# Optimization experiments

Measured on AMD Instinct MI355X. Metric: run time of the kernel, lower is better.

## Reference

```python
"""Hybrid streaming encoder trunk: DEPTH layers, one inference step serving two request groups with shared weights.

Each layer (pre-RMSNorm, plain residual adds):
  1. parallel head-group mixer: one combined input projection D_MODEL -> [B_gate | C_gate | V | U];
     group A (short gated conv, 512 channels): yA = B_gate * causal_dwconv3(C_gate * V)
     group B (S5 diagonal SSM, 32 groups x 16 channels, one 64-dim complex state per group):
        h_t = Abar h_{t-1} + Bbar u_t (lax.associative_scan), y = Re(C h) + D u, y = gelu(y) * sigmoid(gelu(y) W_glu)
     per-group RMSNorm, concat [yA | yB], one output projection.
  2. memory cross-attention (4 heads, head dim 256) into 256 memory tokens (K/V from RMSNorm(mem)).
  3. squared-ReLU MLP (hidden 4*D_MODEL).
Final RMSNorm.

Inputs:
  x_prompt (BATCH, SEQ, D_MODEL), x_sample (DEC_BATCH, DEC_SEQ, D_MODEL), mem_prompt (BATCH, 256, D_MODEL)
  state_conv   (DEPTH, DEC_BATCH, 2, 512)           last 2 conv-input rows (C_gate*V)
  state_ssm_re (DEPTH, DEC_BATCH, 32, 64)           real part of S5 state
  state_ssm_im (DEPTH, DEC_BATCH, 32, 64)           imaginary part of S5 state
  cache_mem_k  (DEPTH, DEC_BATCH, 256, 4, 256)      memory keys
  cache_mem_v  (DEPTH, DEC_BATCH, 256, 4, 256)      memory values
  followed by the per-layer stacked weights.
Output tuple:
  (y_prompt (BATCH, SEQ, D_MODEL),
   y_sample (DEC_BATCH, DEC_SEQ, D_MODEL),
   new_conv_prompt   (DEPTH, BATCH, 2, 512),
   new_ssm_re_prompt (DEPTH, BATCH, 32, 64),
   new_ssm_im_prompt (DEPTH, BATCH, 32, 64),
   new_mem_k_prompt  (DEPTH, BATCH, 256, 4, 256),
   new_mem_v_prompt  (DEPTH, BATCH, 256, 4, 256),
   new_conv_sample   (DEPTH, DEC_BATCH, 2, 512),
   new_ssm_re_sample (DEPTH, DEC_BATCH, 32, 64),
   new_ssm_im_sample (DEPTH, DEC_BATCH, 32, 64))
"""
import math
import jax, jax.numpy as jnp
from jax import lax

D_MODEL = 1024
BATCH = 32
SEQ = 2048
DEPTH = 2
DEC_BATCH = 16
DEC_SEQ = 64

MIX_WIDTH = D_MODEL
CONV_CH = MIX_WIDTH // 2
SSM_WIDTH = MIX_WIDTH - CONV_CH
CONV_K = 3
SSM_GROUP = 16
SSM_GROUPS = SSM_WIDTH // SSM_GROUP
SSM_STATE = 64
IN_PROJ_WIDTH = 3 * CONV_CH + SSM_WIDTH
N_MEM = 256
MEM_HEADS = 4
MEM_HEAD_DIM = D_MODEL // MEM_HEADS
D_FF = 4 * D_MODEL
EPS = 1e-6
DT_MIN = 1e-3
DT_MAX = 1e-1
A_RE_MAX = -1e-4


def _rmsnorm(x, g):
    x32 = x.astype(jnp.float32)
    inv = lax.rsqrt(jnp.mean(x32 * x32, axis=-1, keepdims=True) + EPS)
    return (x32 * inv * g.astype(jnp.float32)).astype(x.dtype)


def _short_conv(b_gate, c_gate, v, conv_state, conv_w):
    xin = c_gate * v
    s = xin.shape[1]
    xp = jnp.concatenate([conv_state.astype(xin.dtype), xin], axis=1)
    out = conv_w[0] * xp[:, 0:s]
    for k in range(1, CONV_K):
        out = out + conv_w[k] * xp[:, k:k + s]
    return b_gate * out, xp[:, -(CONV_K - 1):]


def _lin_combine(e1, e2):
    a1, b1 = e1
    a2, b2 = e2
    return (a1 * a2, a2 * b1 + b2)


def _s5(u, h0_re, h0_im, a_re, a_im, log_dt, b_re, b_im, c_re, c_im, d_skip, w_glu):
    f32 = jnp.float32
    bsz, s, _ = u.shape
    u32 = u.astype(f32).reshape(bsz, s, SSM_GROUPS, SSM_GROUP)
    lam = lax.complex(jnp.minimum(a_re.astype(f32), A_RE_MAX), a_im.astype(f32))
    dt = jnp.exp(log_dt.astype(f32))[:, None]
    a_bar = jnp.exp(lam * dt)
    b_mat = lax.complex(b_re.astype(f32), b_im.astype(f32))
    b_bar = ((a_bar - 1.0) / lam)[:, :, None] * b_mat
    bu = jnp.einsum('bsgh,gph->bsgp', u32.astype(jnp.complex64), b_bar)
    h0 = lax.complex(h0_re.astype(f32), h0_im.astype(f32))
    bu = bu.at[:, 0].add(a_bar * h0)
    a_el = jnp.broadcast_to(a_bar, (1, s) + a_bar.shape)
    _, h = lax.associative_scan(_lin_combine, (a_el, bu), axis=1)
    c_mat = lax.complex(c_re.astype(f32), c_im.astype(f32))
    y = jnp.real(jnp.einsum('bsgp,ghp->bsgh', h, c_mat)) + d_skip.astype(f32).reshape(SSM_GROUPS, SSM_GROUP) * u32
    y = jax.nn.gelu(y.reshape(bsz, s, SSM_WIDTH))
    y = y * jax.nn.sigmoid(y @ w_glu.astype(f32))
    h_last = h[:, -1]
    return (y.astype(u.dtype), jnp.real(h_last).astype(h0_re.dtype), jnp.imag(h_last).astype(h0_re.dtype))


def _mem_kv(mem, g_mem, w_k, w_v):
    b, m, _ = mem.shape
    mn = _rmsnorm(mem, g_mem)
    k = (mn @ w_k).reshape(b, m, MEM_HEADS, MEM_HEAD_DIM)
    v = (mn @ w_v).reshape(b, m, MEM_HEADS, MEM_HEAD_DIM)
    return k, v


def _mem_attend(xn, mem_k, mem_v, w_q, w_o):
    b, s, _ = xn.shape
    q = (xn @ w_q).reshape(b, s, MEM_HEADS, MEM_HEAD_DIM)
    scores = jnp.einsum('bshd,bmhd->bhsm', q, mem_k).astype(jnp.float32) / math.sqrt(MEM_HEAD_DIM)
    probs = jax.nn.softmax(scores, axis=-1).astype(xn.dtype)
    o = jnp.einsum('bhsm,bmhd->bshd', probs, mem_v).reshape(b, s, D_MODEL)
    return o @ w_o


def _layer(x, mem_k, mem_v, conv_state, h_re, h_im,
           g_mix, w_in, conv_w, a_re, a_im, log_dt, b_re, b_im, c_re, c_im, d_skip, w_glu,
           g_grp_a, g_grp_b, w_out, g_xattn, w_q, w_o, g_mlp, w_up, w_down):
    xn = _rmsnorm(x, g_mix)
    proj = xn @ w_in
    b_gate, c_gate, v, u = jnp.split(proj, [CONV_CH, 2 * CONV_CH, 3 * CONV_CH], axis=-1)
    y_a, new_conv = _short_conv(b_gate, c_gate, v, conv_state, conv_w)
    y_b, new_re, new_im = _s5(u, h_re, h_im, a_re, a_im, log_dt, b_re, b_im, c_re, c_im, d_skip, w_glu)
    y = jnp.concatenate([_rmsnorm(y_a, g_grp_a), _rmsnorm(y_b, g_grp_b)], axis=-1)
    x = x + y @ w_out
    x = x + _mem_attend(_rmsnorm(x, g_xattn), mem_k, mem_v, w_q, w_o)
    hdn = jnp.square(jax.nn.relu(_rmsnorm(x, g_mlp) @ w_up))
    x = x + hdn @ w_down
    return x, new_conv, new_re, new_im


def setup_inputs(seed: int = 0) -> dict:
    key = jax.random.key(seed)
    ks = jax.random.split(key, 40)
    f32 = jnp.float32

    def nrm(k, shape, fan_in):
        return jax.random.normal(k, shape, f32) * fan_in ** -0.5

    def gain(k, shape):
        return 1.0 + 0.02 * jax.random.normal(k, shape, f32)

    L, G, P, H = DEPTH, SSM_GROUPS, SSM_STATE, SSM_GROUP
    a_im_base = jnp.pi * jnp.arange(P, dtype=f32)
    return {
        "x_prompt": jax.random.normal(ks[0], (BATCH, SEQ, D_MODEL), f32),
        "x_sample": jax.random.normal(ks[1], (DEC_BATCH, DEC_SEQ, D_MODEL), f32),
        "mem_prompt": jax.random.normal(ks[2], (BATCH, N_MEM, D_MODEL), f32),
        "state_conv": jax.random.normal(ks[3], (L, DEC_BATCH, CONV_K - 1, CONV_CH), f32),
        "state_ssm_re": 0.5 * jax.random.normal(ks[4], (L, DEC_BATCH, G, P), f32),
        "state_ssm_im": 0.5 * jax.random.normal(ks[5], (L, DEC_BATCH, G, P), f32),
        "cache_mem_k": jax.random.normal(ks[6], (L, DEC_BATCH, N_MEM, MEM_HEADS, MEM_HEAD_DIM), f32),
        "cache_mem_v": jax.random.normal(ks[7], (L, DEC_BATCH, N_MEM, MEM_HEADS, MEM_HEAD_DIM), f32),
        "g_mix": gain(ks[8], (L, D_MODEL)),
        "w_in": nrm(ks[9], (L, D_MODEL, IN_PROJ_WIDTH), D_MODEL),
        "conv_w": nrm(ks[10], (L, CONV_K, CONV_CH), CONV_K),
        "ssm_a_re": -0.5 + 0.01 * jax.random.normal(ks[11], (L, G, P), f32),
        "ssm_a_im": a_im_base + 0.01 * jax.random.normal(ks[12], (L, G, P), f32),
        "ssm_log_dt": jax.random.uniform(ks[13], (L, G), f32, math.log(DT_MIN), math.log(DT_MAX)),
        "ssm_b_re": nrm(ks[14], (L, G, P, H), 2 * H),
        "ssm_b_im": nrm(ks[15], (L, G, P, H), 2 * H),
        "ssm_c_re": nrm(ks[16], (L, G, H, P), 2 * P),
        "ssm_c_im": nrm(ks[17], (L, G, H, P), 2 * P),
        "ssm_d": jax.random.normal(ks[18], (L, SSM_WIDTH), f32),
        "w_glu": nrm(ks[19], (L, SSM_WIDTH, SSM_WIDTH), SSM_WIDTH),
        "g_grp_a": gain(ks[20], (L, CONV_CH)),
        "g_grp_b": gain(ks[21], (L, SSM_WIDTH)),
        "w_out": nrm(ks[22], (L, MIX_WIDTH, D_MODEL), MIX_WIDTH),
        "g_xattn": gain(ks[23], (L, D_MODEL)),
        "g_mem": gain(ks[24], (L, D_MODEL)),
        "w_q": nrm(ks[25], (L, D_MODEL, D_MODEL), D_MODEL),
        "w_k": nrm(ks[26], (L, D_MODEL, D_MODEL), D_MODEL),
        "w_v": nrm(ks[27], (L, D_MODEL, D_MODEL), D_MODEL),
        "w_o": nrm(ks[28], (L, D_MODEL, D_MODEL), D_MODEL),
        "g_mlp": gain(ks[29], (L, D_MODEL)),
        "w_up": nrm(ks[30], (L, D_MODEL, D_FF), D_MODEL),
        "w_down": nrm(ks[31], (L, D_FF, D_MODEL), D_FF),
        "g_final": gain(ks[32], (D_MODEL,)),
    }


def reference(x_prompt, x_sample, mem_prompt, state_conv, state_ssm_re, state_ssm_im,
              cache_mem_k, cache_mem_v,
              g_mix, w_in, conv_w, ssm_a_re, ssm_a_im, ssm_log_dt, ssm_b_re, ssm_b_im,
              ssm_c_re, ssm_c_im, ssm_d, w_glu, g_grp_a, g_grp_b, w_out,
              g_xattn, g_mem, w_q, w_k, w_v, w_o, g_mlp, w_up, w_down, g_final):
    bp = x_prompt.shape[0]
    xp = x_prompt
    xs = x_sample
    conv_p, re_p, im_p, mk_p, mv_p = [], [], [], [], []
    conv_s, re_s, im_s = [], [], []
    zero_conv = jnp.zeros((bp, CONV_K - 1, CONV_CH), x_prompt.dtype)
    zero_h = jnp.zeros((bp, SSM_GROUPS, SSM_STATE), x_prompt.dtype)
    for l in range(DEPTH):
        lw = (g_mix[l], w_in[l], conv_w[l], ssm_a_re[l], ssm_a_im[l], ssm_log_dt[l],
              ssm_b_re[l], ssm_b_im[l], ssm_c_re[l], ssm_c_im[l], ssm_d[l], w_glu[l],
              g_grp_a[l], g_grp_b[l], w_out[l], g_xattn[l], w_q[l], w_o[l],
              g_mlp[l], w_up[l], w_down[l])
        mk, mv = _mem_kv(mem_prompt, g_mem[l], w_k[l], w_v[l])
        xp, c_new, r_new, i_new = _layer(xp, mk, mv, zero_conv, zero_h, zero_h, *lw)
        conv_p.append(c_new)
        re_p.append(r_new)
        im_p.append(i_new)
        mk_p.append(mk)
        mv_p.append(mv)
        xs, c_new, r_new, i_new = _layer(xs, cache_mem_k[l], cache_mem_v[l], state_conv[l],
                                         state_ssm_re[l], state_ssm_im[l], *lw)
        conv_s.append(c_new)
        re_s.append(r_new)
        im_s.append(i_new)
    y_prompt = _rmsnorm(xp, g_final)
    y_sample = _rmsnorm(xs, g_final)
    return (y_prompt, y_sample,
            jnp.stack(conv_p), jnp.stack(re_p), jnp.stack(im_p), jnp.stack(mk_p), jnp.stack(mv_p),
            jnp.stack(conv_s), jnp.stack(re_s), jnp.stack(im_s))
```

## Files before the change

kernel.hip:

```cpp
#include <hip/hip_runtime.h>
#include <hip/hip_cooperative_groups.h>
#include <cstdio>
#include <cstdint>
namespace cg = cooperative_groups;
#define NO_SMALL 1
#ifndef REP_PREP
#define REP_PREP 1
#endif
#ifndef REP_SCAN
#define REP_SCAN 1
#endif
#ifndef REP_ATTN
#define REP_ATTN 1
#endif
#ifndef REP_UP
#define REP_UP 1
#endif

#define LAS __attribute__((address_space(3)))
#define GAS __attribute__((address_space(1)))
typedef unsigned short bf16_t;
typedef short bf16x8 __attribute__((ext_vector_type(8)));
typedef short bf16x4 __attribute__((ext_vector_type(4)));
typedef float f32x2 __attribute__((ext_vector_type(2)));
typedef float f32x4 __attribute__((ext_vector_type(4)));
typedef float f32x16 __attribute__((ext_vector_type(16)));
typedef unsigned u32x4 __attribute__((ext_vector_type(4)));
typedef unsigned u32x2 __attribute__((ext_vector_type(2)));

constexpr int D = 1024, NB = 32, SEQ = 2048, NDB = 16, DSEQ = 64, DEPTH = 2;
constexpr int TP = NB * SEQ, TS = NDB * DSEQ, T = TP + TS;
constexpr int NMEM = 256, TM = NB * NMEM, TMS = NDB * NMEM;
constexpr int DFF = 4096, CH = 512;
constexpr float EPS = 1e-6f;
constexpr size_t O_YP = 0, O_YS = O_YP + (size_t)TP * D, O_CONVP = O_YS + (size_t)TS * D, O_REP = O_CONVP + (size_t)DEPTH * NB * 2 * CH,
                 O_IMP = O_REP + (size_t)DEPTH * NB * 32 * 64, O_MKP = O_IMP + (size_t)DEPTH * NB * 32 * 64, O_MVP = O_MKP + (size_t)DEPTH * TM * D,
                 O_CONVS = O_MVP + (size_t)DEPTH * TM * D, O_RES = O_CONVS + (size_t)DEPTH * NDB * 2 * CH, O_IMS = O_RES + (size_t)DEPTH * NDB * 32 * 64,
                 O_END = O_IMS + (size_t)DEPTH * NDB * 32 * 64;
constexpr size_t MiB = 1u << 20;
constexpr size_t WS_SS = 0;
constexpr size_t WS_W = 4 * MiB, W_LAYER = 31 * MiB;
constexpr size_t W_IN = 0, W_GLU = 4 * MiB, W_OUT = 4 * MiB + MiB / 2, W_Q = 6 * MiB + MiB / 2, W_KV = 8 * MiB + MiB / 2, W_O = 12 * MiB + MiB / 2,
                 W_UP = 14 * MiB + MiB / 2, W_DOWN = 22 * MiB + MiB / 2;
constexpr size_t WS_XB = 66 * MiB;
constexpr size_t WS_MNB = 196 * MiB;
constexpr size_t WS_KB = 212 * MiB;
constexpr size_t WS_VT = 244 * MiB;
constexpr size_t WS_KC = 276 * MiB;
constexpr size_t WS_VTC = 292 * MiB;
constexpr size_t WS_BIG = 308 * MiB;
constexpr size_t SZ_T512 = (size_t)T * 512 * 2;
constexpr size_t WS_BG = WS_BIG, WS_XIN = WS_BG + SZ_T512, WS_U = WS_XIN + SZ_T512, WS_YG = WS_U + SZ_T512, WS_YCAT = WS_YG + SZ_T512;
constexpr size_t WS_Q = WS_BG, WS_O = WS_U, WS_HDN = WS_BIG;
constexpr size_t WS_SMALL = WS_BIG + (size_t)T * DFF * 2;
constexpr size_t WS_SCR = WS_SMALL + 4 * MiB;
constexpr size_t WS_END = WS_SCR + 16 * MiB;
constexpr int SM_ARE = 0, SM_AIM = 4096, SM_LOGDT = 8192, SM_BRE = 8256, SM_BIM = SM_BRE + 65536, SM_CRE = SM_BIM + 65536, SM_CIM = SM_CRE + 65536, SM_SD = SM_CIM + 65536,
              SM_CONVW = SM_SD + 1024, SM_SCONV = SM_CONVW + 3072, SM_SRE = SM_SCONV + 32768, SM_SIM = SM_SRE + 65536, SM_GFIN = SM_SIM + 65536, SM_END = SM_GFIN + 1024;
static_assert(WS_YCAT + 2 * SZ_T512 <= WS_END, "ws map");

constexpr int LDS_BYTES = 256 * 528 + 1024;

template <class Tp> __device__ __forceinline__ Tp* as_global(Tp* p) {
#if defined(__HIP_DEVICE_COMPILE__)
    __builtin_assume(!__builtin_amdgcn_is_shared((const __attribute__((address_space(0))) void*)p) && !__builtin_amdgcn_is_private((const __attribute__((address_space(0))) void*)p));
#endif
    return p;
}
__device__ __forceinline__ unsigned cvt_pk_bf16(float lo, float hi) { unsigned r; asm volatile("v_cvt_pk_bf16_f32 %0, %1, %2" : "=v"(r) : "v"(lo), "v"(hi)); return r; }
__device__ __forceinline__ float bf_lo(unsigned w) { return __uint_as_float(w << 16); }
__device__ __forceinline__ float bf_hi(unsigned w) { return __uint_as_float(w & 0xffff0000u); }
__device__ __forceinline__ float wave_sum(float v) {
#pragma unroll
    for (int o = 1; o < 64; o <<= 1) v += __shfl_xor(v, o);
    return v;
}
#define LDS_WAIT() asm volatile("s_waitcnt lgkmcnt(0)" ::: "memory")

namespace pg8 {
constexpr int BM = 256, BK = 64, HALF = 128, HTB = HALF * BK * 2, STAGE_BYTES = 8 * HTB, NXCD = 8, WGM = 8;
__host__ __device__ __forceinline__ int lds_byte(int r, int c) { const int st = (r >> 4) * 2 + (c >> 5), rr = r & 15, cc = c & 31, ob = rr * 64 + cc * 2; return st * 1024 + (ob ^ (((ob >> 9) & 1) << 5)); }
__host__ __device__ __forceinline__ void stage_rc(int b, int& R, int& C) { const int st = b / 1024, sb = b % 1024, swz = sb ^ (((sb >> 9) & 1) << 5); R = (st >> 1) * 16 + swz / 64; C = (st & 1) * 32 + (swz % 64) / 2; }
__host__ __device__ __forceinline__ int perm32(int rho) { const int n = rho >> 4, i = rho & 15; return 8 * (i >> 2) + 4 * n + (i & 3); }

struct Unit { int pm, pn, ko; };
struct Gemm { const bf16_t* A; const bf16_t* Bt; int M, N, K, lda, ldb; };

struct StaticOrder {
    int nM, nN, nwg, G, c;
    __device__ void init(int M, int N, int G_, int c_) { nM = M / BM; nN = N / BM; nwg = nM * nN; G = G_; c = c_; }
    __device__ bool next(int i, Unit& u) const {
        const long L = (long)i * G + c; if (L >= nwg) return false;
        int wgid = (int)L; { const int q = nwg / NXCD, r = nwg % NXCD, xcd = wgid % NXCD, off = wgid / NXCD; wgid = (xcd < r ? xcd * (q + 1) : r * (q + 1) + (xcd - r) * q) + off; }
        const int nig = WGM * nN, gid = wgid / nig, fm = gid * WGM, gsz = (nM - fm) < WGM ? (nM - fm) : WGM;
        u.pm = fm + ((wgid % nig) % gsz); u.pn = (wgid % nig) / gsz; u.ko = 0; return true;
    }
};
struct KSplitOrder {
    int nN, nS, nwg, G, c, kslice_bytes;
    __device__ void init(int M, int N, int nS_, int kslice, int G_, int c_) { nN = N / BM; nS = nS_; nwg = (M / BM) * nN * nS; G = G_; c = c_; kslice_bytes = kslice * 2; }
    __device__ bool next(int i, Unit& u) const {
        const long L = (long)i * G + c; if (L >= nwg) return false;
        const int l = (int)L, sidx = l % nS, t = l / nS; u.pn = t % nN; u.pm = t / nN; u.ko = sidx * kslice_bytes; return true;
    }
};

template <class Epi, bool SP2, class Sched>
__device__ __forceinline__ void gemm_phase(LAS unsigned char* lds, const Gemm g, const Sched& S, const Epi& E) {
    int tid = threadIdx.x; asm volatile("" : "+v"(tid));
    const int wid = __builtin_amdgcn_readfirstlane(tid >> 6), lane = tid & 63, wr = wid >> 2, wc = wid & 3, fr = lane & 15, fq = lane >> 4;
    const int K = g.K, nt = K / BK;
    unsigned voffA[2], voffB[2];
#pragma unroll
    for (int i = 0; i < 2; ++i) { int R, C; stage_rc(tid * 16 + i * 8192, R, C); const int Rb = Epi::PERM ? ((R & ~31) + perm32(R & 31)) : R;
        voffA[i] = (unsigned)(R * g.lda + C) * 2u; voffB[i] = (unsigned)(Rb * g.ldb + C) * 2u; }
    const size_t kstep = (size_t)(BK * 2);
    const size_t hstep = (size_t)HALF * g.lda * 2, hstepB = (size_t)HALF * g.ldb * 2;
    const size_t tstep = 2 * hstep, tstepB = 2 * hstepB;
    const unsigned ldsw = (unsigned)wid * 1024u;
    const int aoff = lds_byte(wr * 64 + fr, fq * 8), boff = lds_byte(wc * 32 + fr, fq * 8);
#define PG8_SA(b, h) (((b) * 2 + (h)) * HTB)
#define PG8_SB(b, h) ((4 + (b) * 2 + (h)) * HTB)
#define PG8_STAGE(bufoff, gbase, voff) do { _Pragma("unroll") for (int _i = 0; _i < 2; ++_i) \
        __builtin_amdgcn_global_load_lds((const unsigned*)((const char*)(gbase) + (voff)[_i]), (LAS unsigned*)(lds + (bufoff) + ldsw + _i * 8192), 16, 0, 0); } while (0)
#define PG8_LDA(dst, b, h) do { _Pragma("unroll") for (int m = 0; m < 4; ++m) _Pragma("unroll") for (int k = 0; k < 2; ++k) dst[m][k] = *(const LAS bf16x8*)(lds + PG8_SA(b, h) + aoff + m * 2048 + k * 1024); } while (0)
#define PG8_LDB(dst, b, h) do { _Pragma("unroll") for (int n = 0; n < 2; ++n) _Pragma("unroll") for (int k = 0; k < 2; ++k) dst[n][k] = *(const LAS bf16x8*)(lds + PG8_SB(b, h) + boff + n * 2048 + k * 1024); } while (0)
#define PG8_MMA(ai, bj, At, Bt) do { __builtin_amdgcn_s_setprio(1); _Pragma("unroll") for (int m = 0; m < 4; ++m) _Pragma("unroll") for (int n = 0; n < 2; ++n) _Pragma("unroll") for (int k = 0; k < 2; ++k) \
        acc[ai][bj][m][n] = __builtin_amdgcn_mfma_f32_16x16x32_bf16(Bt[n][k], At[m][k], acc[ai][bj][m][n], 0, 0, 0); __builtin_amdgcn_s_setprio(0); } while (0)
#define PG8_WAIT_V(n) asm volatile("s_waitcnt vmcnt(" #n ")" ::: "memory")
#define PG8_WAIT_L(n) asm volatile("s_waitcnt lgkmcnt(" #n ")" ::: "memory")
#define PG8_BAR __builtin_amdgcn_s_barrier()
#define PG8_SCHED __builtin_amdgcn_sched_barrier(0)
    Unit cur, nxt; int ui = 0;
    if (!S.next(0, cur)) return;
    f32x4 acc[2][2][4][2];
#pragma unroll
    for (int a = 0; a < 2; ++a)
#pragma unroll
        for (int b = 0; b < 2; ++b)
#pragma unroll
            for (int m = 0; m < 4; ++m)
#pragma unroll
                for (int n = 0; n < 2; ++n) acc[a][b][m][n] = (f32x4){0.f, 0.f, 0.f, 0.f};
    bf16x8 At[4][2], B0[2][2], B1[2][2];
    const char* cA = (const char*)g.A + (size_t)cur.pm * tstep + cur.ko; const char* cB = (const char*)g.Bt + (size_t)cur.pn * tstepB + cur.ko;
    if constexpr (SP2) {
        PG8_STAGE(PG8_SB(0, 0), cB, voffB); PG8_STAGE(PG8_SB(0, 1), cB + hstepB, voffB); PG8_STAGE(PG8_SA(0, 0), cA, voffA); PG8_STAGE(PG8_SA(0, 1), cA + hstep, voffA);
        if (wr == 1) PG8_BAR;
        PG8_WAIT_V(2); PG8_BAR;
        PG8_STAGE(PG8_SB(1, 0), cB + kstep, voffB); PG8_STAGE(PG8_SA(1, 0), cA + kstep, voffA); PG8_STAGE(PG8_SB(1, 1), cB + hstepB + kstep, voffB);
        PG8_WAIT_V(6); PG8_BAR;
    } else {
        PG8_STAGE(PG8_SB(0, 0), cB, voffB); PG8_STAGE(PG8_SA(0, 0), cA, voffA); PG8_STAGE(PG8_SB(0, 1), cB + hstepB, voffB); PG8_STAGE(PG8_SA(0, 1), cA + hstep, voffA);
        if (wr == 1) PG8_BAR;
        PG8_WAIT_V(4); PG8_BAR;
        PG8_STAGE(PG8_SB(1, 0), cB + kstep, voffB); PG8_STAGE(PG8_SA(1, 0), cA + kstep, voffA); PG8_STAGE(PG8_SB(1, 1), cB + hstepB + kstep, voffB);
        PG8_WAIT_V(6); PG8_BAR;
    }
    for (;;) {
        const bool has_next = S.next(ui + 1, nxt);
        const char* nA = has_next ? (const char*)g.A + (size_t)nxt.pm * tstep + nxt.ko : cA; const char* nB = has_next ? (const char*)g.Bt + (size_t)nxt.pn * tstepB + nxt.ko : cB;
        for (int t = 0; t < nt; t += 2) {
            const bool last = (t == nt - 2);
            const char* a1 = cA + (size_t)(t + 1) * kstep;
            const char* a2 = last ? nA : cA + (size_t)(t + 2) * kstep; const char* b2 = last ? nB : cB + (size_t)(t + 2) * kstep;
            const char* a3 = a2 + kstep; const char* b3 = b2 + kstep;
            if constexpr (Epi::MID) { if (t == (nt >> 1)) E.mid(acc, cur, wr, fr); }
            if constexpr (SP2) {
            PG8_LDB(B0, 0, 0); PG8_LDB(B1, 0, 1); PG8_SCHED; PG8_LDA(At, 0, 0); PG8_STAGE(PG8_SA(1, 1), a1 + hstep, voffA);
            PG8_WAIT_V(8); PG8_WAIT_L(0); PG8_BAR; PG8_MMA(0, 0, At, B0); PG8_MMA(0, 1, At, B1); PG8_BAR; PG8_SCHED;
            PG8_LDA(At, 0, 1); PG8_STAGE(PG8_SB(0, 0), b2, voffB); PG8_STAGE(PG8_SB(0, 1), b2 + hstepB, voffB); PG8_STAGE(PG8_SA(0, 0), a2, voffA);
            PG8_WAIT_V(8); PG8_WAIT_L(0); PG8_BAR; PG8_MMA(1, 0, At, B0); PG8_MMA(1, 1, At, B1); PG8_BAR; PG8_SCHED;
            PG8_LDB(B0, 1, 0); PG8_LDB(B1, 1, 1); PG8_SCHED; PG8_LDA(At, 1, 0); PG8_STAGE(PG8_SA(0, 1), a2 + hstep, voffA);
            PG8_WAIT_V(8); PG8_WAIT_L(0); PG8_BAR; PG8_MMA(0, 0, At, B0); PG8_MMA(0, 1, At, B1); PG8_BAR; PG8_SCHED;
            PG8_LDA(At, 1, 1); PG8_STAGE(PG8_SB(1, 0), b3, voffB); PG8_STAGE(PG8_SB(1, 1), b3 + hstepB, voffB); PG8_STAGE(PG8_SA(1, 0), a3, voffA);
            PG8_WAIT_V(8); PG8_WAIT_L(0); PG8_BAR; PG8_MMA(1, 0, At, B0); PG8_MMA(1, 1, At, B1); PG8_BAR; PG8_SCHED;
            } else {
            PG8_LDB(B0, 0, 0); PG8_SCHED; PG8_LDA(At, 0, 0); PG8_STAGE(PG8_SA(1, 1), a1 + hstep, voffA);
            PG8_WAIT_L(8); PG8_BAR; PG8_WAIT_L(0); PG8_MMA(0, 0, At, B0); PG8_BAR; PG8_SCHED;
            PG8_LDB(B1, 0, 1); PG8_STAGE(PG8_SB(0, 0), b2, voffB);
            PG8_BAR; PG8_WAIT_L(0); PG8_MMA(0, 1, At, B1); PG8_BAR;
            PG8_LDA(At, 0, 1); PG8_STAGE(PG8_SA(0, 0), a2, voffA);
            PG8_BAR; PG8_WAIT_L(0); PG8_MMA(1, 0, At, B0); PG8_BAR; PG8_SCHED;
            PG8_STAGE(PG8_SB(0, 1), b2 + hstepB, voffB);
            PG8_WAIT_V(6); PG8_BAR; PG8_MMA(1, 1, At, B1); PG8_BAR;
            PG8_LDB(B0, 1, 0); PG8_SCHED; PG8_LDA(At, 1, 0); PG8_STAGE(PG8_SA(0, 1), a2 + hstep, voffA);
            PG8_WAIT_L(8); PG8_BAR; PG8_WAIT_L(0); PG8_MMA(0, 0, At, B0); PG8_BAR; PG8_SCHED;
            PG8_LDB(B1, 1, 1); PG8_STAGE(PG8_SB(1, 0), b3, voffB);
            PG8_BAR; PG8_WAIT_L(0); PG8_MMA(0, 1, At, B1); PG8_BAR;
            PG8_LDA(At, 1, 1); PG8_STAGE(PG8_SA(1, 0), a3, voffA);
            PG8_BAR; PG8_WAIT_L(0); PG8_MMA(1, 0, At, B0); PG8_BAR; PG8_SCHED;
            PG8_STAGE(PG8_SB(1, 1), b3 + hstepB, voffB);
            PG8_WAIT_V(6); PG8_BAR; PG8_MMA(1, 1, At, B1); PG8_BAR;
// ... 568 lines not shown
#pragma unroll
            for (int e = 0; e < 4; ++e) s += ya[e] * ya[e] + yb[e] * yb[e];
            s = wave_sum(s);
            const float inv = rsqrtf(s * (1.0f / CH) + EPS);
            store8_bf16(YCAT + (size_t)(row0 + tb + j) * D + 512 + c0, ya * inv, yb * inv);
            p2a = p1a; p2b = p1b; p1a = xa; p1b = xb;
        }
    }
}

constexpr int KST = 528, VST = 520;
__device__ __forceinline__ void attn_phase(unsigned char* ws, int l, LAS unsigned char* lds, int G, int bid) {
    int tid = threadIdx.x; asm volatile("" : "+v"(tid));
    const int wave = __builtin_amdgcn_readfirstlane(tid >> 6);
    const bf16_t* Q = (const bf16_t*)(ws + WS_Q); bf16_t* O = (bf16_t*)(ws + WS_O);
    const int NU = NB * 4 * 8 + NDB * 4;
    for (int u = bid; u < NU; u += G) {
        int qrow0, nq, ldv; const bf16_t* Kp; const bf16_t* Vp; int h;
        if (u < NB * 32) { const int b = u >> 5; h = (u >> 3) & 3; const int qt = u & 7; qrow0 = b * SEQ + qt * 256; nq = 256;
            Kp = (const bf16_t*)(ws + WS_KB) + (size_t)l * TM * D + (size_t)(b * NMEM) * D + h * 256; Vp = (const bf16_t*)(ws + WS_VT) + (size_t)l * D * TM + (size_t)(h * 256) * TM + b * NMEM; ldv = TM; }
        else { const int i = u - NB * 32, b = i >> 2; h = i & 3; qrow0 = TP + b * DSEQ; nq = DSEQ;
            Kp = (const bf16_t*)(ws + WS_KC) + (size_t)l * TMS * D + (size_t)(b * NMEM) * D + h * 256; Vp = (const bf16_t*)(ws + WS_VTC) + (size_t)l * D * TMS + (size_t)(h * 256) * TMS + b * NMEM; ldv = TMS; }
        const bool active = wave * 32 < nq;
        __syncthreads();
        int t2 = tid; asm volatile("" : "+v"(t2));
        {
            const int c = t2 & 31, rr = t2 >> 5; const unsigned off = (unsigned)((rr * D + c * 8) * 2); const char* kb = (const char*)Kp;
            LAS unsigned char* ld0 = lds + rr * KST + c * 16;
#pragma unroll
            for (int hb = 0; hb < 4; ++hb) {
                u32x4 v[4];
#pragma unroll
                for (int i = 0; i < 4; ++i) v[i] = *(const GAS u32x4*)(kb + (size_t)(16 * (hb * 4 + i)) * D * 2 + off);
#pragma unroll
                for (int i = 0; i < 4; ++i) *(LAS u32x4*)(ld0 + 16 * (hb * 4 + i) * KST) = v[i];
            }
        }
        bf16x8 qf[16];
        const int r32 = t2 & 31, hh = (t2 >> 5) & 1;
        const int qrow = qrow0 + wave * 32 + r32;
        if (active) {
#pragma unroll
            for (int ks = 0; ks < 16; ++ks) qf[ks] = *(const GAS bf16x8*)(Q + (size_t)qrow * D + h * 256 + 16 * ks + 8 * hh);
        } else {
#pragma unroll
            for (int ks = 0; ks < 16; ++ks) qf[ks] = (bf16x8){0, 0, 0, 0, 0, 0, 0, 0};
        }
        __syncthreads();
        constexpr int NQ = 4, MTQ = 8 / NQ;
        bf16x8 pf[16]; float qmax[NQ], qsum[NQ];
#pragma unroll
        for (int qi = 0; qi < NQ; ++qi) { qmax[qi] = 0.f; qsum[qi] = 1.f; }
        if (active) {
#pragma unroll
            for (int qi = 0; qi < NQ; ++qi) {
                f32x16 sc[MTQ];
#pragma unroll
                for (int mq = 0; mq < MTQ; ++mq)
#pragma unroll
                    for (int e = 0; e < 16; ++e) sc[mq][e] = 0.f;
#pragma unroll
                for (int ks = 0; ks < 16; ++ks)
#pragma unroll
                    for (int mq = 0; mq < MTQ; ++mq) {
                        const bf16x8 kf = *(const LAS bf16x8*)(lds + (32 * (qi * MTQ + mq) + r32) * KST + (16 * ks + 8 * hh) * 2);
                        sc[mq] = __builtin_amdgcn_mfma_f32_32x32x16_bf16(kf, qf[ks], sc[mq], 0, 0, 0);
                    }
                float mx = -3.0e38f;
#pragma unroll
                for (int mq = 0; mq < MTQ; ++mq)
#pragma unroll
                    for (int e = 0; e < 16; ++e) mx = fmaxf(mx, sc[mq][e]);
                mx = fmaxf(mx, __shfl_xor(mx, 32));
                float sum = 0.f;
#pragma unroll
                for (int mq = 0; mq < MTQ; ++mq) {
#pragma unroll
                    for (int e = 0; e < 16; ++e) { const float pe = __builtin_amdgcn_exp2f((sc[mq][e] - mx) * 1.44269504089f); sc[mq][e] = pe; sum += pe; }
#pragma unroll
                    for (int s2 = 0; s2 < 2; ++s2) {
                        u32x4 w; w.x = cvt_pk_bf16(sc[mq][8 * s2 + 0], sc[mq][8 * s2 + 1]); w.y = cvt_pk_bf16(sc[mq][8 * s2 + 2], sc[mq][8 * s2 + 3]);
                        w.z = cvt_pk_bf16(sc[mq][8 * s2 + 4], sc[mq][8 * s2 + 5]); w.w = cvt_pk_bf16(sc[mq][8 * s2 + 6], sc[mq][8 * s2 + 7]);
                        pf[2 * (qi * MTQ + mq) + s2] = __builtin_bit_cast(bf16x8, w);
                    }
                }
                sum += __shfl_xor(sum, 32);
                qmax[qi] = mx; qsum[qi] = sum;
                __builtin_amdgcn_sched_barrier(0);
            }
        } else {
#pragma unroll
            for (int i = 0; i < 16; ++i) pf[i] = (bf16x8){0, 0, 0, 0, 0, 0, 0, 0};
        }
        float fq_[NQ]; float rinv;
        { float M = qmax[0];
#pragma unroll
          for (int qi = 1; qi < NQ; ++qi) M = fmaxf(M, qmax[qi]);
          float tot = 0.f;
#pragma unroll
          for (int qi = 0; qi < NQ; ++qi) { fq_[qi] = __builtin_amdgcn_exp2f((qmax[qi] - M) * 1.44269504089f); tot += fq_[qi] * qsum[qi]; }
          rinv = 1.0f / tot;
#pragma unroll
          for (int qi = 0; qi < NQ; ++qi) fq_[qi] *= rinv; }
        __syncthreads();
        {
            const int c = t2 & 31, rr = t2 >> 5; const unsigned off = (unsigned)((rr * ldv + c * 8) * 2); const char* vb = (const char*)Vp;
            LAS unsigned char* ld0 = lds + rr * VST + c * 16;
#pragma unroll
            for (int hb = 0; hb < 4; ++hb) {
                u32x4 v[4];
#pragma unroll
                for (int i = 0; i < 4; ++i) v[i] = *(const GAS u32x4*)(vb + (size_t)(16 * (hb * 4 + i)) * ldv * 2 + off);
#pragma unroll
                for (int i = 0; i < 4; ++i) { LAS u32x2* d = (LAS u32x2*)(ld0 + 16 * (hb * 4 + i) * VST); d[0] = (u32x2){v[i].x, v[i].y}; d[1] = (u32x2){v[i].z, v[i].w}; }
            }
        }
        __syncthreads();
        if (active) {
#pragma unroll
            for (int dt = 0; dt < 8; ++dt) {
                f32x16 acc[NQ];
#pragma unroll
                for (int qi = 0; qi < NQ; ++qi)
#pragma unroll
                    for (int e = 0; e < 16; ++e) acc[qi][e] = 0.f;
#pragma unroll
                for (int mi = 0; mi < 16 / NQ; ++mi)
#pragma unroll
                    for (int qi = 0; qi < NQ; ++qi) {
                        const int ms = qi * (16 / NQ) + mi;
                        const LAS unsigned char* vp = lds + (32 * dt + r32) * VST + (16 * ms + 4 * hh) * 2;
                        const u32x2 lo = *(const LAS u32x2*)vp, hi = *(const LAS u32x2*)(vp + 16);
                        const u32x4 w = (u32x4){lo.x, lo.y, hi.x, hi.y};
                        acc[qi] = __builtin_amdgcn_mfma_f32_32x32x16_bf16(__builtin_bit_cast(bf16x8, w), pf[ms], acc[qi], 0, 0, 0);
                    }
#pragma unroll
                for (int g4 = 0; g4 < 4; ++g4) {
                    float o4[4];
#pragma unroll
                    for (int e = 0; e < 4; ++e) { float v = 0.f;
#pragma unroll
                        for (int qi = 0; qi < NQ; ++qi) v = fmaf(acc[qi][4 * g4 + e], fq_[qi], v);
                        o4[e] = v; }
                    u32x2 w; w.x = cvt_pk_bf16(o4[0], o4[1]); w.y = cvt_pk_bf16(o4[2], o4[3]);
                    *(GAS u32x2*)(O + (size_t)qrow * D + h * 256 + 32 * dt + 8 * g4 + 4 * hh) = w;
                }
                __builtin_amdgcn_sched_barrier(0);
            }
        }
    }
    __syncthreads();
}

constexpr bool USE_SP2 = true;
__global__ void __launch_bounds__(512, 2) hybrid_fwd(Args a) {
    extern __shared__ __attribute__((aligned(16))) unsigned char lds_raw[];
    LAS unsigned char* lds = (LAS unsigned char*)lds_raw;
    cg::grid_group grid = cg::this_grid();
    const int tid = threadIdx.x, lane = tid & 63, wave = __builtin_amdgcn_readfirstlane(tid >> 6);
    const int G = gridDim.x, bid = blockIdx.x;
    unsigned char* ws = as_global(a.ws);
    const int NGW = G * 8;

#ifndef NO_PREP
    for (int rep = 0; rep < REP_PREP; ++rep) { prep_phase(ws, lds, bid * 8 + wave, NGW, wave, lane); __syncthreads(); }
#endif
    grid.sync();

#define FRESH() unsigned char* wsp = ws; int ll = l, bb = bid, gg = G; asm volatile("" : "+s"(wsp), "+s"(ll), "+s"(bb), "+s"(gg)); wsp = as_global(wsp); float* outp = as_global(a.out); (void)outp; unsigned char* wl = wsp + WS_W + (size_t)ll * W_LAYER; (void)wl
#define SSA(k) ss_arr(wsp, 1 + 4 * ll + (k))
#pragma unroll 1
    for (int l = 0; l < DEPTH; ++l) {
        {
            FRESH();
            pg8::Gemm g{(const bf16_t*)(wsp + WS_XB), (const bf16_t*)(wl + W_IN), T, 2048, D, D, D}; pg8::StaticOrder S; S.init(T, 2048, gg, bb);
            EpiInProj E{(bf16_t*)(wsp + WS_BG), (bf16_t*)(wsp + WS_XIN), (bf16_t*)(wsp + WS_U), ll == 0 ? ss_arr(wsp, 0) : ss_arr(wsp, 4), outp + O_CONVP + (size_t)ll * NB * 2 * CH, outp + O_CONVS + (size_t)ll * NDB * 2 * CH};
#ifndef NO_GEMM
            pg8::gemm_phase<EpiInProj, USE_SP2, pg8::StaticOrder>(lds, g, S, E);
#endif
#ifndef NO_SMALL
            small_gemm(g.A, g.Bt, 2048, D, E, bb >= (gg >> 1) ? bb - (gg >> 1) : -1, gg >> 1);
#endif
        }
        {
            FRESH();
            pg8::Gemm g{(const bf16_t*)(wsp + WS_MNB), (const bf16_t*)(wl + W_KV), TM, 2048, D, D, D}; pg8::StaticOrder S; S.init(TM, 2048, gg, bb);
            EpiKV E{outp + O_MKP + (size_t)ll * TM * D, outp + O_MVP + (size_t)ll * TM * D, (bf16_t*)(wsp + WS_KB) + (size_t)ll * TM * D, invmem_arr(wsp)};
#ifndef NO_GEMM
            pg8::gemm_phase<EpiKV, USE_SP2, pg8::StaticOrder>(lds, g, S, E);
#endif
        }
        {
            FRESH();
            pg8::Gemm g{(const bf16_t*)(wl + W_KV) + (size_t)D * D, (const bf16_t*)(wsp + WS_MNB), D, TM, D, D, D}; pg8::StaticOrder S; S.init(D, TM, gg, (bb + gg - (32 % gg)) % gg);
            EpiVT E{(bf16_t*)(wsp + WS_VT) + (size_t)ll * D * TM, invmem_arr(wsp)};
#ifndef NO_GEMM
            pg8::gemm_phase<EpiVT, USE_SP2, pg8::StaticOrder>(lds, g, S, E);
#endif
        }
        grid.sync();
        {
            FRESH();
            int tid2 = threadIdx.x; asm volatile("" : "+v"(tid2)); const int lane2 = tid2 & 63;
            const int w = wave * gg + bb; const int NGW2 = gg * 8;
            for (int rep = 0; rep < REP_SCAN; ++rep) {
#ifndef NO_SCAN
            for (int it = w; it < NB * 32 + NDB * 32; it += NGW2) scan_item(wsp, outp, ll, it, lds + wave * SCAN_LDS_WAVE, lane2);
#endif
#ifndef NO_CONV
            for (int run = NGW2 - 1 - w; run < T / 64; run += NGW2) conv_run(wsp, ll, run, lane2);
#endif
            }
        }
        grid.sync();
        {
            FRESH();
            pg8::Gemm g{(const bf16_t*)(wsp + WS_YG), (const bf16_t*)(wl + W_GLU), T, CH, CH, CH, CH}; pg8::StaticOrder S; S.init(T, CH, gg, bb);
            EpiGLU E{(const bf16_t*)(wsp + WS_YG), (bf16_t*)(wsp + WS_YCAT), SSA(0)};
#ifndef NO_GEMM
            pg8::gemm_phase<EpiGLU, USE_SP2, pg8::StaticOrder>(lds, g, S, E);
#endif
#ifndef NO_SMALL
            small_gemm(g.A, g.Bt, CH, CH, E, bb, gg);
#endif
        }
        grid.sync();
        {
            FRESH();
            pg8::Gemm g{(const bf16_t*)(wsp + WS_YCAT), (const bf16_t*)(wl + W_OUT), T, D, D, D, D}; pg8::StaticOrder S; S.init(T, D, gg, bb);
            EpiRes<true> E{(bf16_t*)(wsp + WS_XB), SSA(1), SSA(0)};
#ifndef NO_GEMM
            pg8::gemm_phase<EpiRes<true>, USE_SP2, pg8::StaticOrder>(lds, g, S, E);
#endif
#ifndef NO_SMALL
            small_gemm(g.A, g.Bt, D, D, E, bb, gg);
#endif
        }
        grid.sync();
        {
            FRESH();
            pg8::Gemm g{(const bf16_t*)(wsp + WS_XB), (const bf16_t*)(wl + W_Q), T, D, D, D, D}; pg8::StaticOrder S; S.init(T, D, gg, bb);
            EpiScale<0> E{(bf16_t*)(wsp + WS_Q), D, SSA(1)};
#ifndef NO_GEMM
            pg8::gemm_phase<EpiScale<0>, USE_SP2, pg8::StaticOrder>(lds, g, S, E);
#endif
#ifndef NO_SMALL
            small_gemm(g.A, g.Bt, D, D, E, bb, gg);
#endif
        }
        grid.sync();
        {
            FRESH();
#ifndef NO_ATTN
            for (int rep = 0; rep < REP_ATTN; ++rep) attn_phase(wsp, ll, lds, gg, bb);
#endif
        }
        grid.sync();
        {
            FRESH();
            pg8::Gemm g{(const bf16_t*)(wsp + WS_O), (const bf16_t*)(wl + W_O), T, D, D, D, D}; pg8::StaticOrder S; S.init(T, D, gg, bb);
            EpiRes<false> E{(bf16_t*)(wsp + WS_XB), SSA(2), nullptr};
#ifndef NO_GEMM
            pg8::gemm_phase<EpiRes<false>, USE_SP2, pg8::StaticOrder>(lds, g, S, E);
#endif
#ifndef NO_SMALL
            small_gemm(g.A, g.Bt, D, D, E, bb, gg);
#endif
        }
        grid.sync();
        {
            FRESH();
            pg8::Gemm g{(const bf16_t*)(wsp + WS_XB), (const bf16_t*)(wl + W_UP), T, DFF, D, D, D}; pg8::StaticOrder S; S.init(T, DFF, gg, bb);
            EpiScale<1> E{(bf16_t*)(wsp + WS_HDN), DFF, SSA(2)};
#ifndef NO_GEMM
            for (int rep = 0; rep < REP_UP; ++rep) pg8::gemm_phase<EpiScale<1>, USE_SP2, pg8::StaticOrder>(lds, g, S, E);
#endif
#ifndef NO_SMALL
            small_gemm(g.A, g.Bt, DFF, D, E, bb, gg);
#endif
        }
        grid.sync();
        {
            FRESH();
            pg8::Gemm g{(const bf16_t*)(wsp + WS_HDN), (const bf16_t*)(wl + W_DOWN), TP, D, DFF, DFF, DFF}; pg8::StaticOrder S; S.init(TP, D, gg, bb);
            EpiRes<false> E{(bf16_t*)(wsp + WS_XB), SSA(3), nullptr};
#if !defined(NO_GEMM)
            pg8::gemm_phase<EpiRes<false>, USE_SP2, pg8::StaticOrder>(lds, g, S, E);
#endif
        }
        {
            FRESH();
            pg8::Gemm g{(const bf16_t*)(wsp + WS_HDN) + (size_t)TP * DFF, (const bf16_t*)(wl + W_DOWN), TS, D, D, DFF, DFF}; pg8::KSplitOrder S; S.init(TS, D, 4, D, gg, bb);
            EpiAtomic E{(float*)(wsp + WS_SCR)};
#if !defined(NO_GEMM)
            pg8::gemm_phase<EpiAtomic, USE_SP2, pg8::KSplitOrder>(lds, g, S, E);
#endif
        }
        grid.sync();
        {
            FRESH();
            int tid4 = threadIdx.x; asm volatile("" : "+v"(tid4)); const int lane4 = tid4 & 63;
            GAS float* scr = (GAS float*)(wsp + WS_SCR); GAS float* ss3 = (GAS float*)SSA(3);
            for (int r = bb * 8 + wave; r < TS; r += gg * 8) {
                GAS f32x4* sp = (GAS f32x4*)(scr + (size_t)r * D) + lane4; GAS u32x2* xp = (GAS u32x2*)((bf16_t*)(wsp + WS_XB) + (size_t)(TP + r) * D) + lane4;
                float ssum = 0.f;
#pragma unroll
                for (int j = 0; j < 4; ++j) { const f32x4 d = (sp[64 * j] + sp[64 * j + (size_t)TS * D / 4]) + (sp[64 * j + 2 * ((size_t)TS * D / 4)] + sp[64 * j + 3 * ((size_t)TS * D / 4)]); const u32x2 w = xp[64 * j];
                    const f32x4 x = (f32x4){bf_lo(w.x), bf_hi(w.x), bf_lo(w.y), bf_hi(w.y)} + d;
                    ssum += (x[0] * x[0] + x[1] * x[1]) + (x[2] * x[2] + x[3] * x[3]);
                    u32x2 o; o.x = cvt_pk_bf16(x[0], x[1]); o.y = cvt_pk_bf16(x[2], x[3]); xp[64 * j] = o; }
                ssum = wave_sum(ssum);
                if (lane4 == 0) ss3[TP + r] = ssum;
            }
        }
        grid.sync();
    }
    {
        int tid3 = threadIdx.x; asm volatile("" : "+v"(tid3)); const int lane = tid3 & 63;
        const bf16_t* XB = (const bf16_t*)(ws + WS_XB); const float* ssf = ss_arr(ws, 1 + 4 + 3); const GAS float* gf = (const GAS float*)(ws + WS_SMALL) + SM_GFIN;
        f32x4 gv[4];
#pragma unroll
        for (int j = 0; j < 4; ++j) gv[j] = *(const GAS f32x4*)(gf + 256 * j + 4 * lane);
        for (int m0 = (bid * 8 + wave) * 4; m0 < T; m0 += NGW * 4) {
            u32x2 wv[4][4]; float inv[4];
#pragma unroll
            for (int r = 0; r < 4; ++r) { const GAS u32x2* xr = (const GAS u32x2*)(XB + (size_t)(m0 + r) * D) + lane;
#pragma unroll
                for (int j = 0; j < 4; ++j) wv[r][j] = xr[64 * j];
                inv[r] = rsqrtf(((const GAS float*)ssf)[m0 + r] * (1.0f / D) + EPS); }
#pragma unroll
            for (int r = 0; r < 4; ++r) { GAS f32x4* o = (GAS f32x4*)(a.out + (size_t)(m0 + r) * D) + lane;
#pragma unroll
                for (int j = 0; j < 4; ++j) { const u32x2 w = wv[r][j]; o[64 * j] = (f32x4){bf_lo(w.x), bf_hi(w.x), bf_lo(w.y), bf_hi(w.y)} * inv[r] * gv[j]; } }
        }
    }
}

extern "C" void kernel_launch(void* const* d_in, const int* in_sizes, int n_in, void* d_out, int out_size, void* d_ws, size_t ws_size, hipStream_t stream) {
    static int grid = 0;
    if (grid == 0) {
        if (n_in != 33 || (size_t)out_size != O_END || ws_size < WS_END) { fprintf(stderr, "kernel_launch: unexpected sizes n_in %d out %d ws %zu (need %zu)\n", n_in, out_size, ws_size, (size_t)WS_END); grid = -1; return; }
        int dev = 0, cus = 0, per_cu = 0;
        (void)hipGetDevice(&dev); (void)hipDeviceGetAttribute(&cus, hipDeviceAttributeMultiprocessorCount, dev);
        if (hipFuncSetAttribute((const void*)hybrid_fwd, hipFuncAttributeMaxDynamicSharedMemorySize, LDS_BYTES) != hipSuccess) { fprintf(stderr, "kernel_launch: hipFuncSetAttribute failed\n"); grid = -1; return; }
        if (hipOccupancyMaxActiveBlocksPerMultiprocessor(&per_cu, (const void*)hybrid_fwd, 512, LDS_BYTES) != hipSuccess || per_cu < 1) { fprintf(stderr, "kernel_launch: occupancy query says %d\n", per_cu); per_cu = 1; }
        (void)hipGetLastError();
        grid = cus > 0 ? cus : 256;
    }
    if (grid < 0) return;
    Args a{};
    for (int i = 0; i < 33; ++i) a.in[i] = (const float*)d_in[i];
    a.out = (float*)d_out; a.ws = (unsigned char*)d_ws;
    void* args[] = {&a};
    hipError_t e = hipLaunchCooperativeKernel((const void*)hybrid_fwd, dim3(grid), dim3(512), args, LDS_BYTES, stream);
    if (e != hipSuccess) fprintf(stderr, "kernel_launch: cooperative launch failed: %s (grid %d)\n", hipGetErrorString(e), grid);
}
```

Measured before the change: 5.212 ms.

## Replace cooperative grid.sync with hierarchical per-XCD atomic barrier

Replaces most grid-wide cooperative-groups syncs inside the layer loop with a custom two-level barrier. Blocks first arrive on a counter for their own XCD, then one representative per XCD arrives on a top-level counter, with spin-waits on generation counters and a timeout fallback. This is meant to cut the cost of device-wide barrier traffic across chiplets in a kernel that synchronises about ten times per layer. It adds a hipMemsetAsync before each launch and risks correctness problems with memory ordering or XCD-id detection, and a spin timeout that silently breaks out of the barrier.

Measured after the change: 4.922 ms. -5.6%, faster.

```diff
diff --git a/kernel.hip b/kernel.hip
--- a/kernel.hip
+++ b/kernel.hip
@@ -39,6 +39,7 @@
                  O_END = O_IMS + (size_t)DEPTH * NDB * 32 * 64;
 constexpr size_t MiB = 1u << 20;
 constexpr size_t WS_SS = 0;
+constexpr size_t WS_BAR = 3 * MiB + MiB / 2, BAR_BYTES = 16384;
 constexpr size_t WS_W = 4 * MiB, W_LAYER = 31 * MiB;
 constexpr size_t W_IN = 0, W_GLU = 4 * MiB, W_OUT = 4 * MiB + MiB / 2, W_Q = 6 * MiB + MiB / 2, W_KV = 8 * MiB + MiB / 2, W_O = 12 * MiB + MiB / 2,
                  W_UP = 14 * MiB + MiB / 2, W_DOWN = 22 * MiB + MiB / 2;
@@ -913,11 +914,83 @@
     __syncthreads();
 }
 
+#define XB_TMO      128
+#define XB_XCNT(j)  (256  + 64 * (j))
+#define XB_XSUB(j)  (1280 + 64 * (j))
+#define XB_XGEN(j)  (2304 + 64 * (j))
+#define XB_TOP      3328
+#define XB_TOPGEN   3392
+#define XCD_BAR_WORDS 3456
+#define XB_SPIN_CAP (1u << 18)
+
+__device__ __forceinline__ unsigned xb_ld(unsigned* p)              { return __hip_atomic_load(p, __ATOMIC_RELAXED, __HIP_MEMORY_SCOPE_AGENT); }
+__device__ __forceinline__ unsigned xb_add(unsigned* p, unsigned v) { return __hip_atomic_fetch_add(p, v, __ATOMIC_RELAXED, __HIP_MEMORY_SCOPE_AGENT); }
+__device__ __forceinline__ unsigned xb_xcc_id() { return (unsigned)__builtin_amdgcn_s_getreg((3 << 11) | 20) & 0xFu; }
+#define XB_SPIN(cond, bar) do { unsigned _sp = 0; while (cond) { __builtin_amdgcn_s_sleep(1); \
+    if ((++_sp & 255u) == 0u) { if (xb_ld(&(bar)[XB_TMO])) break; if (_sp > XB_SPIN_CAP) { atomicAdd(&(bar)[XB_TMO], 1u); break; } } } } while (0)
+
+struct XcdBarrier {
+    unsigned* bar; unsigned x;
+    volatile LAS unsigned* st;
+};
+
+__device__ __forceinline__ XcdBarrier xcd_barrier_post(unsigned* bar, volatile LAS unsigned* st) {
+    XcdBarrier b; b.bar = bar; b.x = xb_xcc_id(); b.st = st;
+    if (threadIdx.x == 0) (void)xb_add(&bar[XB_XCNT(b.x)], 1u);
+    return b;
+}
+__device__ __forceinline__ void xcd_barrier_complete(unsigned* bar, unsigned x, unsigned& nloc, unsigned& nx) {
+    const unsigned G = gridDim.x * gridDim.y * gridDim.z;
+    unsigned sum, cnt, mine, sp = 0u;
+    for (;;) {
+        sum = 0u; cnt = 0u; mine = 0u;
+#pragma unroll
+        for (unsigned j = 0; j < 16; ++j) { const unsigned c = xb_ld(&bar[XB_XCNT(j)]); sum += c; cnt += (c > 0u) ? 1u : 0u; mine = (j == x) ? c : mine; }
+        if (sum == G) break;
+        __builtin_amdgcn_s_sleep(1);
+        if ((++sp & 255u) == 0u) { if (xb_ld(&bar[XB_TMO])) break; if (sp > XB_SPIN_CAP) { atomicAdd(&bar[XB_TMO], 1u); break; } }
+    }
+    nloc = mine > 0u ? mine : 1u; nx = cnt > 0u ? cnt : 1u;
+}
+
+__device__ __forceinline__ void xcd_barrier(const XcdBarrier& b) {
+    asm volatile("s_waitcnt vmcnt(0)" ::: "memory");
+    __syncthreads();
+    if (threadIdx.x == 0) {
+        unsigned* bar = b.bar;
+        __builtin_amdgcn_s_waitcnt(0);
+        unsigned nloc = b.st[0], nx = b.st[1];
+        if (nloc == 0u) { xcd_barrier_complete(bar, b.x, nloc, nx); b.st[0] = nloc; b.st[1] = nx; }
+        const unsigned old = xb_add(&bar[XB_XSUB(b.x)], 1u);
+        const unsigned gen = old / nloc;
+        if (old + 1u == (gen + 1u) * nloc) {
+            __builtin_amdgcn_fence(__ATOMIC_RELEASE, "agent");
+            asm volatile("s_waitcnt vmcnt(0)" ::: "memory");
+            const unsigned og = xb_add(&bar[XB_TOP], 1u);
+            const unsigned tg = og / nx;
+            if (og + 1u == (tg + 1u) * nx) xb_add(&bar[XB_TOPGEN], 1u);
+            else XB_SPIN(xb_ld(&bar[XB_TOPGEN]) == tg, bar);
+            __builtin_amdgcn_fence(__ATOMIC_ACQUIRE, "agent");
+            xb_add(&bar[XB_XGEN(b.x)], 1u);
+            asm volatile("s_waitcnt vmcnt(0)" ::: "memory");
+        } else {
+            XB_SPIN(xb_ld(&bar[XB_XGEN(b.x)]) == gen, bar);
+            __builtin_amdgcn_fence(__ATOMIC_ACQUIRE, "agent");
+            asm volatile("s_waitcnt vmcnt(0)" ::: "memory");
+        }
+    }
+    __syncthreads();
+}
+
 constexpr bool USE_SP2 = true;
 __global__ void __launch_bounds__(512, 2) hybrid_fwd(Args a) {
     extern __shared__ __attribute__((aligned(16))) unsigned char lds_raw[];
     LAS unsigned char* lds = (LAS unsigned char*)lds_raw;
     cg::grid_group grid = cg::this_grid();
+    volatile LAS unsigned* bst = (volatile LAS unsigned*)(lds + LDS_BYTES - 64);
+    if (threadIdx.x < 16) bst[threadIdx.x] = 0u;
+    __syncthreads();
+    const XcdBarrier xbar = xcd_barrier_post((unsigned*)(a.ws + WS_BAR), bst);
     const int tid = threadIdx.x, lane = tid & 63, wave = __builtin_amdgcn_readfirstlane(tid >> 6);
     const int G = gridDim.x, bid = blockIdx.x;
     unsigned char* ws = as_global(a.ws);
@@ -959,7 +1032,7 @@
             pg8::gemm_phase<EpiVT, USE_SP2, pg8::StaticOrder>(lds, g, S, E);
 #endif
         }
-        grid.sync();
+        xcd_barrier(xbar);
         {
             FRESH();
             int tid2 = threadIdx.x; asm volatile("" : "+v"(tid2)); const int lane2 = tid2 & 63;
@@ -973,7 +1046,7 @@
 #endif
             }
         }
-        grid.sync();
+        xcd_barrier(xbar);
         {
             FRESH();
             pg8::Gemm g{(const bf16_t*)(wsp + WS_YG), (const bf16_t*)(wl + W_GLU), T, CH, CH, CH, CH}; pg8::StaticOrder S; S.init(T, CH, gg, bb);
@@ -985,7 +1058,7 @@
             small_gemm(g.A, g.Bt, CH, CH, E, bb, gg);
 #endif
         }
-        grid.sync();
+        xcd_barrier(xbar);
         {
             FRESH();
             pg8::Gemm g{(const bf16_t*)(wsp + WS_YCAT), (const bf16_t*)(wl + W_OUT), T, D, D, D, D}; pg8::StaticOrder S; S.init(T, D, gg, bb);
@@ -997,7 +1070,7 @@
             small_gemm(g.A, g.Bt, D, D, E, bb, gg);
 #endif
         }
-        grid.sync();
+        xcd_barrier(xbar);
         {
             FRESH();
             pg8::Gemm g{(const bf16_t*)(wsp + WS_XB), (const bf16_t*)(wl + W_Q), T, D, D, D, D}; pg8::StaticOrder S; S.init(T, D, gg, bb);
@@ -1009,14 +1082,14 @@
             small_gemm(g.A, g.Bt, D, D, E, bb, gg);
 #endif
         }
-        grid.sync();
+        xcd_barrier(xbar);
         {
             FRESH();
 #ifndef NO_ATTN
             for (int rep = 0; rep < REP_ATTN; ++rep) attn_phase(wsp, ll, lds, gg, bb);
 #endif
         }
-        grid.sync();
+        xcd_barrier(xbar);
         {
             FRESH();
             pg8::Gemm g{(const bf16_t*)(wsp + WS_O), (const bf16_t*)(wl + W_O), T, D, D, D, D}; pg8::StaticOrder S; S.init(T, D, gg, bb);
@@ -1028,7 +1101,7 @@
             small_gemm(g.A, g.Bt, D, D, E, bb, gg);
 #endif
         }
-        grid.sync();
+        xcd_barrier(xbar);
         {
             FRESH();
             pg8::Gemm g{(const bf16_t*)(wsp + WS_XB), (const bf16_t*)(wl + W_UP), T, DFF, D, D, D}; pg8::StaticOrder S; S.init(T, DFF, gg, bb);
@@ -1040,7 +1113,7 @@
             small_gemm(g.A, g.Bt, DFF, D, E, bb, gg);
 #endif
         }
-        grid.sync();
+        xcd_barrier(xbar);
         {
             FRESH();
             pg8::Gemm g{(const bf16_t*)(wsp + WS_HDN), (const bf16_t*)(wl + W_DOWN), TP, D, DFF, DFF, DFF}; pg8::StaticOrder S; S.init(TP, D, gg, bb);
@@ -1057,7 +1130,7 @@
             pg8::gemm_phase<EpiAtomic, USE_SP2, pg8::KSplitOrder>(lds, g, S, E);
 #endif
         }
-        grid.sync();
+        xcd_barrier(xbar);
         {
             FRESH();
             int tid4 = threadIdx.x; asm volatile("" : "+v"(tid4)); const int lane4 = tid4 & 63;
@@ -1074,7 +1147,7 @@
                 if (lane4 == 0) ss3[TP + r] = ssum;
             }
         }
-        grid.sync();
+        xcd_barrier(xbar);
     }
     {
         int tid3 = threadIdx.x; asm volatile("" : "+v"(tid3)); const int lane = tid3 & 63;
@@ -1109,6 +1182,7 @@
         grid = cus > 0 ? cus : 256;
     }
     if (grid < 0) return;
+    if (hipMemsetAsync((char*)d_ws + WS_BAR, 0, BAR_BYTES, stream) != hipSuccess) { fprintf(stderr, "kernel_launch: hipMemsetAsync failed\n"); return; }
     Args a{};
     for (int i = 0; i < 33; ++i) a.in[i] = (const float*)d_in[i];
     a.out = (float*)d_out; a.ws = (unsigned char*)d_ws;
```
